# Performance work log

Measured on AMD Instinct MI355X. Metric: run time of the kernel, lower is better.

The kernel has to match this reference:

```python
"""Hybrid decoder block with parallel head groups (Hymba-style integration).

Each layer does the following.
  h = RMSNorm(x)
  [B, C, xa | q, k, v] = h @ W_in          (one combined input projection)
  group A (short gated conv): ya = B * causal_dwconv3(C * xa), then a per-group RMSNorm
  group B (differential attention, rotary on q/k): yb = subLN(softmax(q1 k1^T) - lam * softmax(q2 k2^T)) V * (1 - lam_init)
  x = x + concat([ya, yb]) @ W_out          (one output projection)
  x = x + W_down( silu(g) * u ),  [g, u] = causal_dwconv3(RMSNorm(x) @ W_up) + b
The output is RMSNorm(x) after DEPTH layers.

Inputs: x (BATCH, SEQ, D_MODEL) float32, plus per-layer parameters stacked on a leading DEPTH axis.
Output: (BATCH, SEQ, D_MODEL).
"""
import math
import jax, jax.numpy as jnp
from jax import lax

D_MODEL = 1024
BATCH = 16
SEQ = 2048
DEPTH = 1

MIX_WIDTH = D_MODEL
CONV_WIDTH = MIX_WIDTH // 2
SHORT_CONV_K = 3
ATTN_WIDTH = MIX_WIDTH - CONV_WIDTH
ATTN_HALF_DIM = 64
ATTN_V_DIM = 2 * ATTN_HALF_DIM
ATTN_HEADS = ATTN_WIDTH // ATTN_V_DIM
QK_WIDTH = ATTN_HEADS * 2 * ATTN_HALF_DIM
IN_WIDTH = 3 * CONV_WIDTH + 2 * QK_WIDTH + ATTN_WIDTH
D_FF = 256 * ((int(8 * D_MODEL / 3) + 255) // 256)
FFN_CONV_K = 3
ROPE_THETA = 10000.0
NORM_EPS = 1e-6
SUBLN_EPS = 1e-5
Q_BLOCK = 128


def rmsnorm(x, g, eps=NORM_EPS):
    xf = x.astype(jnp.float32)
    y = xf * lax.rsqrt(jnp.mean(xf * xf, axis=-1, keepdims=True) + eps)
    return (y * g.astype(jnp.float32)).astype(x.dtype)


def causal_dwconv(u, w):
    k = w.shape[0]
    s = u.shape[1]
    up = jnp.pad(u, ((0, 0), (k - 1, 0), (0, 0)))
    y = up[:, 0:s] * w[0]
    for j in range(1, k):
        y = y + up[:, j:j + s] * w[j]
    return y


def rope_tables(seq, dim):
    inv = ROPE_THETA ** (-jnp.arange(0, dim, 2, dtype=jnp.float32) / dim)
    ang = jnp.arange(seq, dtype=jnp.float32)[:, None] * inv[None, :]
    return jnp.cos(ang), jnp.sin(ang)


def apply_rope(x, cos, sin):
    half = x.shape[-1] // 2
    xf = x.astype(jnp.float32)
    x1, x2 = xf[..., :half], xf[..., half:]
    c = cos[None, :, None, :]
    s = sin[None, :, None, :]
    return jnp.concatenate([x1 * c - x2 * s, x2 * c + x1 * s], axis=-1).astype(x.dtype)


def diff_attention(q, k, v, lam, subln_g, lambda_init):
    b, s = q.shape[0], q.shape[1]
    q = q * (ATTN_HALF_DIM ** -0.5)
    outs = []
    for i in range(s // Q_BLOCK):
        s0 = i * Q_BLOCK
        e = s0 + Q_BLOCK
        qb = q[:, s0:e]
        kb = k[:, :e]
        vb = v[:, :e]
        sc = jnp.einsum('bqhd,bkhd->bhqk', qb, kb).astype(jnp.float32)
        mask = (s0 + jnp.arange(Q_BLOCK))[:, None] >= jnp.arange(e)[None, :]
        sc = jnp.where(mask[None, None], sc, -jnp.inf)
        p = jax.nn.softmax(sc, axis=-1).reshape(b, ATTN_HEADS, 2, Q_BLOCK, e)
        a = p[:, :, 0] - lam * p[:, :, 1]
        outs.append(jnp.einsum('bhqk,bkhe->bqhe', a.astype(vb.dtype), vb))
    o = jnp.concatenate(outs, axis=1)
    o = rmsnorm(o, subln_g, SUBLN_EPS) * (1.0 - lambda_init)
    return o.reshape(b, s, ATTN_HEADS * ATTN_V_DIM)


def setup_inputs(seed: int = 0) -> dict:
    key = jax.random.key(seed)
    ks = jax.random.split(key, 18)
    f32 = jnp.float32
    nrm = lambda k, shape, scale: jax.random.normal(k, shape, f32) * scale
    return {
        "x": nrm(ks[0], (BATCH, SEQ, D_MODEL), 1.0),
        "norm1_g": 1.0 + nrm(ks[1], (DEPTH, D_MODEL), 0.02),
        "w_in": nrm(ks[2], (DEPTH, D_MODEL, IN_WIDTH), D_MODEL ** -0.5),
        "short_conv_w": nrm(ks[3], (DEPTH, SHORT_CONV_K, CONV_WIDTH), SHORT_CONV_K ** -0.5),
        "mix_a_norm_g": 1.0 + nrm(ks[4], (DEPTH, CONV_WIDTH), 0.02),
        "lambda_q1": nrm(ks[5], (DEPTH, ATTN_HALF_DIM), 0.1),
        "lambda_k1": nrm(ks[6], (DEPTH, ATTN_HALF_DIM), 0.1),
        "lambda_q2": nrm(ks[7], (DEPTH, ATTN_HALF_DIM), 0.1),
        "lambda_k2": nrm(ks[8], (DEPTH, ATTN_HALF_DIM), 0.1),
        "subln_g": 1.0 + nrm(ks[9], (DEPTH, ATTN_V_DIM), 0.02),
        "w_out": nrm(ks[10], (DEPTH, MIX_WIDTH, D_MODEL), MIX_WIDTH ** -0.5),
        "norm2_g": 1.0 + nrm(ks[11], (DEPTH, D_MODEL), 0.02),
        "w_up": nrm(ks[12], (DEPTH, D_MODEL, 2 * D_FF), D_MODEL ** -0.5),
        "ffn_conv_w": nrm(ks[13], (DEPTH, FFN_CONV_K, 2 * D_FF), FFN_CONV_K ** -0.5),
        "ffn_conv_b": nrm(ks[14], (DEPTH, 2 * D_FF), 0.01),
        "w_down": nrm(ks[15], (DEPTH, D_FF, D_MODEL), D_FF ** -0.5),
        "final_g": 1.0 + nrm(ks[16], (D_MODEL,), 0.02),
    }


def reference(x, norm1_g, w_in, short_conv_w, mix_a_norm_g, lambda_q1, lambda_k1,
              lambda_q2, lambda_k2, subln_g, w_out, norm2_g, w_up, ffn_conv_w,
              ffn_conv_b, w_down, final_g):
    b, s, _ = x.shape
    cos, sin = rope_tables(s, ATTN_HALF_DIM)
    c1 = CONV_WIDTH
    c2 = 2 * CONV_WIDTH
    c3 = 3 * CONV_WIDTH
    c4 = c3 + QK_WIDTH
    c5 = c4 + QK_WIDTH
    for l in range(DEPTH):
        lambda_init = 0.8 - 0.6 * math.exp(-0.3 * l)
        h = rmsnorm(x, norm1_g[l])
        proj = h @ w_in[l]
        gate_b = proj[..., 0:c1]
        gate_c = proj[..., c1:c2]
        xa = proj[..., c2:c3]
        q = proj[..., c3:c4].reshape(b, s, 2 * ATTN_HEADS, ATTN_HALF_DIM)
        k = proj[..., c4:c5].reshape(b, s, 2 * ATTN_HEADS, ATTN_HALF_DIM)
        v = proj[..., c5:].reshape(b, s, ATTN_HEADS, ATTN_V_DIM)
        ya = gate_b * causal_dwconv(gate_c * xa, short_conv_w[l])
        ya = rmsnorm(ya, mix_a_norm_g[l])
        q = apply_rope(q, cos, sin)
        k = apply_rope(k, cos, sin)
        lam = (jnp.exp(jnp.sum(lambda_q1[l].astype(jnp.float32) * lambda_k1[l].astype(jnp.float32)))
               - jnp.exp(jnp.sum(lambda_q2[l].astype(jnp.float32) * lambda_k2[l].astype(jnp.float32)))
               + lambda_init)
        yb = diff_attention(q, k, v, lam, subln_g[l], lambda_init)
        x = x + jnp.concatenate([ya, yb], axis=-1) @ w_out[l]
        h = rmsnorm(x, norm2_g[l])
        up = causal_dwconv(h @ w_up[l], ffn_conv_w[l]) + ffn_conv_b[l]
        g, u = up[..., :D_FF], up[..., D_FF:]
        x = x + (jax.nn.silu(g) * u) @ w_down[l]
    return rmsnorm(x, final_g)
```

## Files before the change

### kernel.hip

```cpp
#include <hip/hip_runtime.h>
#include <hip/hip_cooperative_groups.h>
#include <cstdio>
#include <cstdint>
#include <cmath>
namespace pg8 {
#define PG8_LAS __attribute__((address_space(3)))
typedef unsigned short bf16_t;
typedef short bf16x8 __attribute__((ext_vector_type(8)));
typedef float f32x4 __attribute__((ext_vector_type(4)));
typedef unsigned u32x4 __attribute__((ext_vector_type(4)));
constexpr int BM = 256, BK = 64, HALF = 128, HTB = HALF * BK * 2  , STAGE_BYTES = 8 * HTB, NXCD = 8, WGM = 8;

__host__ __device__ __forceinline__ int lds_byte(int r, int c) { const int st = (r >> 4) * 2 + (c >> 5), rr = r & 15, cc = c & 31, ob = rr * 64 + cc * 2; return st * 1024 + (ob ^ (((ob >> 9) & 1) << 5)); }
__host__ __device__ __forceinline__ void stage_rc(int b, int& R, int& C) { const int st = b / 1024, sb = b % 1024, swz = sb ^ (((sb >> 9) & 1) << 5); R = (st >> 1) * 16 + swz / 64; C = (st & 1) * 32 + (swz % 64) / 2; }
__host__ __device__ __forceinline__ int perm32(int rho) { const int n = rho >> 4, i = rho & 15; return 8 * (i >> 2) + 4 * n + (i & 3); }

struct Unit { int pm, pn; };
struct Gemm { const bf16_t* A; const bf16_t* Bt; int M, N, K; };

struct StaticOrder {
    int nM, nN, nwg, G, c;
    __host__ __device__ void init(int M, int N, int G_, int c_) { nM = M / BM; nN = N / BM; nwg = nM * nN; G = G_; c = c_; }
    __host__ __device__ bool next(int i, Unit& u) const {
        const long L = (long)i * G + c; if (L >= nwg) return false;
        int wgid = (int)L; { const int q = nwg / NXCD, r = nwg % NXCD, xcd = wgid % NXCD, off = wgid / NXCD; wgid = (xcd < r ? xcd * (q + 1) : r * (q + 1) + (xcd - r) * q) + off; }
        const int nig = WGM * nN, gid = wgid / nig, fm = gid * WGM, gsz = (nM - fm) < WGM ? (nM - fm) : WGM;
        u.pm = fm + ((wgid % nig) % gsz); u.pn = (wgid % nig) / gsz; return true;
    }
    __device__ __forceinline__ void a_ready(const Unit&) const {}
    __device__ __forceinline__ void done(const Unit&) const {}
};

__device__ __forceinline__ unsigned cvt_pk_bf16(float lo, float hi) { unsigned r; asm volatile("v_cvt_pk_bf16_f32 %0, %1, %2" : "=v"(r) : "v"(lo), "v"(hi)); return r; }
typedef float f32x2 __attribute__((ext_vector_type(2)));
typedef unsigned u32x2 __attribute__((ext_vector_type(2)));
__device__ __forceinline__ float dpp_ror1(float v) { return __builtin_bit_cast(float, __builtin_amdgcn_update_dpp(0, __builtin_bit_cast(int, v), 0x121, 0xf, 0xf, false)); }
__device__ __forceinline__ float dpp_ror2(float v) { return __builtin_bit_cast(float, __builtin_amdgcn_update_dpp(0, __builtin_bit_cast(int, v), 0x122, 0xf, 0xf, false)); }

struct EpiProj {
    static constexpr bool PERM = true, AFTER_DRAIN = false;
    bf16_t* O; const float* rs; const float* cosT; const float* sinT; float qscale;
    __device__ __forceinline__ void operator()(f32x4 (&acc)[2][2][4][2], const Unit& u, int wr, int wc, int fr, int fq) const {
        asm volatile("" : "+v"(fr), "+v"(fq));
        const int row0 = u.pm * BM + wr * 64 + fr, col0 = u.pn * BM + wc * 32 + 8 * fq;
        const bool rope = (u.pn >= 6 && u.pn < 10); const float sc = (u.pn == 6 || u.pn == 7) ? qscale : 1.f;
        const int i0 = (wc & 1) * 16 + 4 * fq;
#pragma unroll
        for (int ai = 0; ai < 2; ++ai)
#pragma unroll
            for (int m = 0; m < 4; ++m) { const int row = row0 + ai * HALF + m * 16; const float r = rs[row]; bf16_t* rowp = O + (size_t)row * 3072 + col0;
                f32x4 cs = (f32x4){1.f, 1.f, 1.f, 1.f}, sn = (f32x4){0.f, 0.f, 0.f, 0.f};
                if (rope) { const int pos = row & 2047; cs = *(const f32x4*)(cosT + pos * 32 + i0); sn = *(const f32x4*)(sinT + pos * 32 + i0); cs = cs * sc; sn = sn * sc; }
#pragma unroll
                for (int bj = 0; bj < 2; ++bj) { f32x4 v0 = acc[ai][bj][m][0] * r, v1 = acc[ai][bj][m][1] * r;
                    if (rope) { const f32x4 a0 = v0, a1 = v1;
                        v0[0] = a0[0] * cs[0] - a0[1] * sn[0]; v0[1] = a0[1] * cs[0] + a0[0] * sn[0]; v0[2] = a0[2] * cs[1] - a0[3] * sn[1]; v0[3] = a0[3] * cs[1] + a0[2] * sn[1];
                        v1[0] = a1[0] * cs[2] - a1[1] * sn[2]; v1[1] = a1[1] * cs[2] + a1[0] * sn[2]; v1[2] = a1[2] * cs[3] - a1[3] * sn[3]; v1[3] = a1[3] * cs[3] + a1[2] * sn[3]; }
                    u32x4 w; w.x = cvt_pk_bf16(v0[0], v0[1]); w.y = cvt_pk_bf16(v0[2], v0[3]); w.z = cvt_pk_bf16(v1[0], v1[1]); w.w = cvt_pk_bf16(v1[2], v1[3]);
                    *(u32x4*)(rowp + bj * HALF) = w; } }
    }
};

template <bool WITH_BF16> struct EpiRes {
    static constexpr bool PERM = true, AFTER_DRAIN = false;
    const float* base; float* out; bf16_t* xb; float* ss;
    __device__ __forceinline__ void operator()(f32x4 (&acc)[2][2][4][2], const Unit& u, int wr, int wc, int fr, int fq) const {
        asm volatile("" : "+v"(fr), "+v"(fq));
        const int row0 = u.pm * BM + wr * 64 + fr, col0 = u.pn * BM + wc * 32 + 8 * fq;
#pragma unroll
        for (int ai = 0; ai < 2; ++ai)
#pragma unroll
            for (int m = 0; m < 4; ++m) { const int row = row0 + ai * HALF + m * 16; const size_t off = (size_t)row * 1024 + col0; float s = 0.f;
#pragma unroll
                for (int bj = 0; bj < 2; ++bj) { const f32x4 b0 = *(const f32x4*)(base + off + bj * HALF), b1 = *(const f32x4*)(base + off + bj * HALF + 4);
                    const f32x4 o0 = b0 + acc[ai][bj][m][0], o1 = b1 + acc[ai][bj][m][1];
                    *(f32x4*)(out + off + bj * HALF) = o0; *(f32x4*)(out + off + bj * HALF + 4) = o1;
                    s += (o0[0] * o0[0] + o0[1] * o0[1]) + (o0[2] * o0[2] + o0[3] * o0[3]); s += (o1[0] * o1[0] + o1[1] * o1[1]) + (o1[2] * o1[2] + o1[3] * o1[3]);
                    if (WITH_BF16) { u32x4 w; w.x = cvt_pk_bf16(o0[0], o0[1]); w.y = cvt_pk_bf16(o0[2], o0[3]); w.z = cvt_pk_bf16(o1[0], o1[1]); w.w = cvt_pk_bf16(o1[2], o1[3]); *(u32x4*)(xb + off + bj * HALF) = w; } }
                s += __shfl_xor(s, 16); s += __shfl_xor(s, 32);
                if (fq == 0) ss[(size_t)row * 16 + u.pn * 4 + wc] = s;
                if (m & 1) asm volatile("" ::: "memory"); }
    }
};

struct EpiUp {
    static constexpr bool PERM = true, AFTER_DRAIN = false;
    bf16_t* act; const float* ss2; const float* cw; const float* cb; float* hb; PG8_LAS float* halo;
    __device__ __forceinline__ void operator()(f32x4 (&acc)[2][2][4][2], const Unit& u, int wr, int wc, int fr, int fq) const {
        asm volatile("" : "+v"(fr), "+v"(fq));
        const int rowt = wr * 64 + fr, cit = wc * 32 + 8 * fq;
#pragma unroll
        for (int ai = 0; ai < 2; ++ai)
#pragma unroll
            for (int m = 0; m < 4; ++m) { const int row = u.pm * BM + ai * HALF + rowt + m * 16;
                const f32x4 a = *(const f32x4*)(ss2 + (size_t)row * 16 + 4 * fq);
                float s = (a[0] + a[1]) + (a[2] + a[3]); s += __shfl_xor(s, 16); s += __shfl_xor(s, 32);
                const float r = 1.0f / sqrtf(s * (1.0f / 1024.0f) + 1e-6f);
#pragma unroll
                for (int bj = 0; bj < 2; ++bj)
#pragma unroll
                    for (int n = 0; n < 2; ++n) acc[ai][bj][m][n] = acc[ai][bj][m][n] * r;
                if (m & 1) asm volatile("" ::: "memory"); }
        if (fr >= 14) {
#pragma unroll
            for (int ai = 0; ai < 2; ++ai)
#pragma unroll
                for (int bj = 0; bj < 2; ++bj)
#pragma unroll
                    for (int n = 0; n < 2; ++n) *(PG8_LAS f32x4*)(halo + (((2 * ai + wr) * 2 + (fr - 14)) * 256 + bj * HALF + cit + 4 * n)) = acc[ai][bj][3][n];
        }
        if (wr == 0 && fr < 2) {
#pragma unroll
            for (int bj = 0; bj < 2; ++bj)
#pragma unroll
                for (int n = 0; n < 2; ++n) *(f32x4*)(hb + ((size_t)(u.pm * 4 + fr) * 5632 + u.pn * BM + bj * HALF + cit + 4 * n)) = acc[0][bj][0][n];
        }
        if (wr == 1 && fr >= 14) {
#pragma unroll
            for (int bj = 0; bj < 2; ++bj)
#pragma unroll
                for (int n = 0; n < 2; ++n) *(f32x4*)(hb + ((size_t)(u.pm * 4 + 2 + (fr - 14)) * 5632 + u.pn * BM + bj * HALF + cit + 4 * n)) = acc[1][bj][3][n];
        }
        asm volatile("s_waitcnt lgkmcnt(0)" ::: "memory"); __builtin_amdgcn_s_barrier(); asm volatile("" ::: "memory");
#pragma unroll
        for (int n = 0; n < 2; ++n) {
            const int jc = u.pn * HALF + cit + 4 * n;
            const f32x4 wg0 = *(const f32x4*)(cw + jc), wg1 = *(const f32x4*)(cw + 5632 + jc), wg2 = *(const f32x4*)(cw + 2 * 5632 + jc), bg = *(const f32x4*)(cb + jc);
            const f32x4 wu0 = *(const f32x4*)(cw + 2816 + jc), wu1 = *(const f32x4*)(cw + 5632 + 2816 + jc), wu2 = *(const f32x4*)(cw + 2 * 5632 + 2816 + jc), bu = *(const f32x4*)(cb + 2816 + jc);
#pragma unroll
            for (int ai = 0; ai < 2; ++ai) {
                const int k = 2 * ai + wr;
                f32x4 pg = (f32x4){0.f, 0.f, 0.f, 0.f}, pu = (f32x4){0.f, 0.f, 0.f, 0.f};
                if (k > 0) { pg = *(const PG8_LAS f32x4*)(halo + (((k - 1) * 2 + (fr & 1)) * 256 + cit + 4 * n)); pu = *(const PG8_LAS f32x4*)(halo + (((k - 1) * 2 + (fr & 1)) * 256 + HALF + cit + 4 * n)); }
#pragma unroll
                for (int m = 0; m < 4; ++m) {
                    const f32x4 cg = acc[ai][0][m][n], cu = acc[ai][1][m][n]; f32x4 o;
#pragma unroll
                    for (int e = 0; e < 4; ++e) {
                        const float a1 = dpp_ror1(pg[e]), a2 = dpp_ror2(pg[e]), c1 = dpp_ror1(cg[e]), c2 = dpp_ror2(cg[e]);
                        const float p1 = fr == 0 ? a1 : c1, p2 = fr < 2 ? a2 : c2;
                        const float G = wg2[e] * cg[e] + wg1[e] * p1 + wg0[e] * p2 + bg[e];
                        const float d1 = dpp_ror1(pu[e]), d2 = dpp_ror2(pu[e]), e1 = dpp_ror1(cu[e]), e2 = dpp_ror2(cu[e]);
                        const float q1 = fr == 0 ? d1 : e1, q2 = fr < 2 ? d2 : e2;
                        const float U = wu2[e] * cu[e] + wu1[e] * q1 + wu0[e] * q2 + bu[e];
                        const float sg = __builtin_amdgcn_rcpf(1.0f + __builtin_amdgcn_exp2f(-1.4426950408889634f * G));
                        o[e] = G * sg * U;
                    }
                    u32x2 w; w.x = cvt_pk_bf16(o[0], o[1]); w.y = cvt_pk_bf16(o[2], o[3]);
                    *(u32x2*)(act + (size_t)(u.pm * BM + ai * HALF + rowt + m * 16) * 2816 + jc) = w;
                    pg = cg; pu = cu;
                    asm volatile("" ::: "memory");
                }
            }
        }
    }
};

template <class Epi, class Sched, bool ALIGN_EPI = false, bool SP2 = false>
__device__ __forceinline__ void gemm_phase(PG8_LAS unsigned char* lds, const Gemm g, const Sched& S, const Epi& E) {
    int tid_ = threadIdx.x; asm volatile("" : "+v"(tid_));
    const int tid = tid_, wid = __builtin_amdgcn_readfirstlane(tid >> 6), lane = tid & 63, wr = wid >> 2, wc = wid & 3, fr = lane & 15, fq = lane >> 4;
    const int K = g.K, nt = K / BK;
    unsigned voffA[2], voffB[2];
#pragma unroll
    for (int i = 0; i < 2; ++i) { int R, C; stage_rc(tid * 16 + i * 8192, R, C); const int Rb = Epi::PERM ? ((R & ~31) + perm32(R & 31)) : R;
        voffA[i] = (unsigned)(R * K + C) * 2u; voffB[i] = (unsigned)(Rb * K + C) * 2u; }
    const size_t kstep = (size_t)(BK * 2);
    const size_t hstep = (size_t)HALF * K * 2;
    const size_t tstep = 2 * hstep;
    const unsigned ldsw = (unsigned)wid * 1024u;
    const int aoff = lds_byte(wr * 64 + fr, fq * 8), boff = lds_byte(wc * 32 + fr, fq * 8);
#define PG8_SA(b, h) (((b) * 2 + (h)) * HTB)
#define PG8_SB(b, h) ((4 + (b) * 2 + (h)) * HTB)
#define PG8_STAGE(bufoff, gbase, voff) do { _Pragma("unroll") for (int _i = 0; _i < 2; ++_i) \
        __builtin_amdgcn_global_load_lds((const unsigned*)((const char*)(gbase) + (voff)[_i]), (PG8_LAS unsigned*)(lds + (bufoff) + ldsw + _i * 8192), 16, 0, 0); } while (0)
#define PG8_LDA(dst, b, h) do { _Pragma("unroll") for (int m = 0; m < 4; ++m) _Pragma("unroll") for (int k = 0; k < 2; ++k) dst[m][k] = *(const PG8_LAS bf16x8*)(lds + PG8_SA(b, h) + aoff + m * 2048 + k * 1024); } while (0)
#define PG8_LDB(dst, b, h) do { _Pragma("unroll") for (int n = 0; n < 2; ++n) _Pragma("unroll") for (int k = 0; k < 2; ++k) dst[n][k] = *(const PG8_LAS bf16x8*)(lds + PG8_SB(b, h) + boff + n * 2048 + k * 1024); } while (0)
#define PG8_MMA(ai, bj, At, Bt) do { __builtin_amdgcn_s_setprio(1); _Pragma("unroll") for (int m = 0; m < 4; ++m) _Pragma("unroll") for (int n = 0; n < 2; ++n) _Pragma("unroll") for (int k = 0; k < 2; ++k) \
        acc[ai][bj][m][n] = __builtin_amdgcn_mfma_f32_16x16x32_bf16(Bt[n][k], At[m][k], acc[ai][bj][m][n], 0, 0, 0); __builtin_amdgcn_s_setprio(0); } while (0)
#define PG8_WAIT_V(n) asm volatile("s_waitcnt vmcnt(" #n ")" ::: "memory")
#define PG8_WAIT_L(n) asm volatile("s_waitcnt lgkmcnt(" #n ")" ::: "memory")
#define PG8_BAR __builtin_amdgcn_s_barrier()
#define PG8_SCHED __builtin_amdgcn_sched_barrier(0)
    Unit cur, nxt; int ui = 0;
    if (!S.next(0, cur)) return;
    f32x4 acc[2][2][4][2];
#pragma unroll
    for (int a = 0; a < 2; ++a)
#pragma unroll
        for (int b = 0; b < 2; ++b)
#pragma unroll
            for (int m = 0; m < 4; ++m)
#pragma unroll
                for (int n = 0; n < 2; ++n) acc[a][b][m][n] = (f32x4){0.f, 0.f, 0.f, 0.f};
    bf16x8 At[4][2], B0[2][2], B1[2][2];
    const char* cA = (const char*)g.A + (size_t)cur.pm * tstep; const char* cB = (const char*)g.Bt + (size_t)cur.pn * tstep;
    S.a_ready(cur);
    if constexpr (SP2) {
        PG8_STAGE(PG8_SB(0, 0), cB, voffB); PG8_STAGE(PG8_SB(0, 1), cB + hstep, voffB); PG8_STAGE(PG8_SA(0, 0), cA, voffA); PG8_STAGE(PG8_SA(0, 1), cA + hstep, voffA);
        if (wr == 1) PG8_BAR;
        PG8_WAIT_V(2); PG8_BAR;
        PG8_STAGE(PG8_SB(1, 0), cB + kstep, voffB); PG8_STAGE(PG8_SA(1, 0), cA + kstep, voffA); PG8_STAGE(PG8_SB(1, 1), cB + hstep + kstep, voffB);
        PG8_WAIT_V(6); PG8_BAR;
    } else {
        PG8_STAGE(PG8_SB(0, 0), cB, voffB); PG8_STAGE(PG8_SA(0, 0), cA, voffA); PG8_STAGE(PG8_SB(0, 1), cB + hstep, voffB); PG8_STAGE(PG8_SA(0, 1), cA + hstep, voffA);
        if (wr == 1) PG8_BAR;
        PG8_WAIT_V(4); PG8_BAR;
        PG8_STAGE(PG8_SB(1, 0), cB + kstep, voffB); PG8_STAGE(PG8_SA(1, 0), cA + kstep, voffA); PG8_STAGE(PG8_SB(1, 1), cB + hstep + kstep, voffB);
        PG8_WAIT_V(6); PG8_BAR;
    }
    for (;;) {
        const bool has_next = S.next(ui + 1, nxt);
        const char* nA = has_next ? (const char*)g.A + (size_t)nxt.pm * tstep : cA; const char* nB = has_next ? (const char*)g.Bt + (size_t)nxt.pn * tstep : cB;
        for (int t = 0; t < nt; t += 2) {
            const bool last = (t == nt - 2);
            const char* a1 = cA + (size_t)(t + 1) * kstep;
            const char* a2 = last ? nA : cA + (size_t)(t + 2) * kstep; const char* b2 = last ? nB : cB + (size_t)(t + 2) * kstep;
            const char* a3 = a2 + kstep; const char* b3 = b2 + kstep;
            if (last && has_next) S.a_ready(nxt);
            if constexpr (SP2) {
            PG8_LDB(B0, 0, 0); PG8_LDB(B1, 0, 1); PG8_SCHED; PG8_LDA(At, 0, 0); PG8_STAGE(PG8_SA(1, 1), a1 + hstep, voffA);
            PG8_WAIT_V(8); PG8_WAIT_L(0); PG8_BAR; PG8_MMA(0, 0, At, B0); PG8_MMA(0, 1, At, B1); PG8_BAR; PG8_SCHED;
            PG8_LDA(At, 0, 1); PG8_STAGE(PG8_SB(0, 0), b2, voffB); PG8_STAGE(PG8_SB(0, 1), b2 + hstep, voffB); PG8_STAGE(PG8_SA(0, 0), a2, voffA);
            PG8_WAIT_V(8); PG8_WAIT_L(0); PG8_BAR; PG8_MMA(1, 0, At, B0); PG8_MMA(1, 1, At, B1); PG8_BAR; PG8_SCHED;
            PG8_LDB(B0, 1, 0); PG8_LDB(B1, 1, 1); PG8_SCHED; PG8_LDA(At, 1, 0); PG8_STAGE(PG8_SA(0, 1), a2 + hstep, voffA);
            PG8_WAIT_V(8); PG8_WAIT_L(0); PG8_BAR; PG8_MMA(0, 0, At, B0); PG8_MMA(0, 1, At, B1); PG8_BAR; PG8_SCHED;
            PG8_LDA(At, 1, 1); PG8_STAGE(PG8_SB(1, 0), b3, voffB); PG8_STAGE(PG8_SB(1, 1), b3 + hstep, voffB); PG8_STAGE(PG8_SA(1, 0), a3, voffA);
            PG8_WAIT_V(8); PG8_WAIT_L(0); PG8_BAR; PG8_MMA(1, 0, At, B0); PG8_MMA(1, 1, At, B1); PG8_BAR; PG8_SCHED;
            } else {
            PG8_LDB(B0, 0, 0); PG8_SCHED; PG8_LDA(At, 0, 0); PG8_STAGE(PG8_SA(1, 1), a1 + hstep, voffA);
            PG8_WAIT_L(8); PG8_BAR; PG8_WAIT_L(0); PG8_MMA(0, 0, At, B0); PG8_BAR; PG8_SCHED;
            PG8_LDB(B1, 0, 1); PG8_STAGE(PG8_SB(0, 0), b2, voffB);
            PG8_BAR; PG8_WAIT_L(0); PG8_MMA(0, 1, At, B1); PG8_BAR;
            PG8_LDA(At, 0, 1); PG8_STAGE(PG8_SA(0, 0), a2, voffA);
// ... 300 lines not shown
constexpr size_t WS_PROJ = 240 * MiB;
constexpr size_t WS_ACT = 240 * MiB;
constexpr size_t WS_END = 432 * MiB;
constexpr int RING_BYTES = 131072, MISC_OFF = RING_BYTES + 64, HALO_OFF = RING_BYTES + 512, LDS_BYTES = 147456;

#define GAS __attribute__((address_space(1)))
#define LAS __attribute__((address_space(3)))
typedef unsigned short bf16;
typedef unsigned v4u __attribute__((ext_vector_type(4)));
typedef float f32x4 __attribute__((ext_vector_type(4)));
#define LDS_WAIT() asm volatile("s_waitcnt lgkmcnt(0)" ::: "memory")
typedef GAS unsigned gu32;
#define RLX_AGENT __ATOMIC_RELAXED, __HIP_MEMORY_SCOPE_AGENT
#define XB_TMO      128
#define XB_XCNT(j)  (256  + 64 * (j))
#define XB_XSUB(j)  (1280 + 64 * (j))
#define XB_XGEN(j)  (2304 + 64 * (j))
#define XB_TOP      3328
#define XB_TOPGEN   3392
#define XCD_BAR_WORDS 3456
#define XB_SPIN_CAP (1u << 18)

__device__ __forceinline__ unsigned xb_ld(unsigned* p)              { return __hip_atomic_load(p, __ATOMIC_RELAXED, __HIP_MEMORY_SCOPE_AGENT); }
__device__ __forceinline__ unsigned xb_add(unsigned* p, unsigned v) { return __hip_atomic_fetch_add(p, v, __ATOMIC_RELAXED, __HIP_MEMORY_SCOPE_AGENT); }
__device__ __forceinline__ unsigned xb_xcc_id() { return (unsigned)__builtin_amdgcn_s_getreg((3 << 11) | 20) & 0xFu; }
#define XB_SPIN(cond, bar) do { unsigned _sp = 0; while (cond) { __builtin_amdgcn_s_sleep(1); \
    if ((++_sp & 255u) == 0u) { if (xb_ld(&(bar)[XB_TMO])) break; if (_sp > XB_SPIN_CAP) { atomicAdd(&(bar)[XB_TMO], 1u); break; } } } } while (0)

struct XcdBarrier {
    unsigned* bar; unsigned x;
    volatile LAS unsigned* st;
};

__device__ __forceinline__ XcdBarrier xcd_barrier_post(unsigned* bar, volatile LAS unsigned* st) {
    XcdBarrier b; b.bar = bar; b.x = xb_xcc_id(); b.st = st;
    if (threadIdx.x == 0) (void)xb_add(&bar[XB_XCNT(b.x)], 1u);
    return b;
}
__device__ __forceinline__ void xcd_barrier_complete(unsigned* bar, unsigned x, unsigned& nloc, unsigned& nx) {
    const unsigned G = gridDim.x * gridDim.y * gridDim.z;
    unsigned sum, cnt, mine, sp = 0u;
    for (;;) {
        sum = 0u; cnt = 0u; mine = 0u;
#pragma unroll
        for (unsigned j = 0; j < 16; ++j) { const unsigned c = xb_ld(&bar[XB_XCNT(j)]); sum += c; cnt += (c > 0u) ? 1u : 0u; mine = (j == x) ? c : mine; }
        if (sum == G) break;
        __builtin_amdgcn_s_sleep(1);
        if ((++sp & 255u) == 0u) { if (xb_ld(&bar[XB_TMO])) break; if (sp > XB_SPIN_CAP) { atomicAdd(&bar[XB_TMO], 1u); break; } }
    }
    nloc = mine > 0u ? mine : 1u; nx = cnt > 0u ? cnt : 1u;
}

__device__ __forceinline__ void xcd_barrier(const XcdBarrier& b) {
    asm volatile("s_waitcnt vmcnt(0)" ::: "memory");
    __syncthreads();
    if (threadIdx.x == 0) {
        unsigned* bar = b.bar;
        __builtin_amdgcn_s_waitcnt(0);
        unsigned nloc = b.st[0], nx = b.st[1];
        if (nloc == 0u) { xcd_barrier_complete(bar, b.x, nloc, nx); b.st[0] = nloc; b.st[1] = nx; }
        const unsigned old = xb_add(&bar[XB_XSUB(b.x)], 1u);
        const unsigned gen = old / nloc;
        if (old + 1u == (gen + 1u) * nloc) {
            __builtin_amdgcn_fence(__ATOMIC_RELEASE, "agent");
            asm volatile("s_waitcnt vmcnt(0)" ::: "memory");
            const unsigned og = xb_add(&bar[XB_TOP], 1u);
            const unsigned tg = og / nx;
            if (og + 1u == (tg + 1u) * nx) xb_add(&bar[XB_TOPGEN], 1u);
            else XB_SPIN(xb_ld(&bar[XB_TOPGEN]) == tg, bar);
            __builtin_amdgcn_fence(__ATOMIC_ACQUIRE, "agent");
            xb_add(&bar[XB_XGEN(b.x)], 1u);
            asm volatile("s_waitcnt vmcnt(0)" ::: "memory");
        } else {
            XB_SPIN(xb_ld(&bar[XB_XGEN(b.x)]) == gen, bar);
            __builtin_amdgcn_fence(__ATOMIC_ACQUIRE, "agent");
            asm volatile("s_waitcnt vmcnt(0)" ::: "memory");
        }
    }
    __syncthreads();
}

__device__ __forceinline__ unsigned f2bf(float f) { unsigned u = __builtin_bit_cast(unsigned, f); return (u + 0x7fffu + ((u >> 16) & 1u)) >> 16; }
__device__ __forceinline__ unsigned pk2(float lo, float hi) { return f2bf(lo) | (f2bf(hi) << 16); }
__device__ __forceinline__ float bflo(unsigned w) { return __builtin_bit_cast(float, w << 16); }
__device__ __forceinline__ float bfhi(unsigned w) { return __builtin_bit_cast(float, w & 0xffff0000u); }
__device__ __forceinline__ float wave_sum(float v) {
#pragma unroll
    for (int o = 1; o < 64; o <<= 1) v += __shfl_xor(v, o);
    return v;
}
template <int MODE> __device__ __forceinline__ int rowmap(int n) {
    if (MODE == 0) return n;
    if (MODE == 1) {
        if (n < QOFF || n >= VOFF) return n;
        const int d = n & 63; return (n & ~63) + ((d & 31) << 1) + (d >> 5);
    }
    const int u = n >= FF ? 1 : 0; const int j = u ? n - FF : n;
    return ((j >> 7) << 8) + (u << 7) + (j & 127);
}
template <int MODE> __device__ __forceinline__ void p0_transpose_item(const float* W, int K, int N, bf16* WT, const float* gain, LAS float* scr, int item, int lane) {
    const int nblk = N / 32, kb = item / nblk, nb = item % nblk, k0 = 64 * kb, n0 = 32 * nb;
#pragma unroll 8
    for (int i = 0; i < 32; ++i) { const int kk = 2 * i + (lane >> 5); float w = W[(size_t)(k0 + kk) * N + n0 + (lane & 31)]; if (gain) w *= gain[k0 + kk]; scr[kk * 33 + (lane & 31)] = w; }
    LDS_WAIT(); asm volatile("" ::: "memory");
    const int c = lane & 7;
#pragma unroll
    for (int j = 0; j < 4; ++j) { const int n = (lane >> 3) + 8 * j; const LAS float* s = scr + (8 * c) * 33 + n;
        v4u o; o.x = pk2(s[0 * 33], s[1 * 33]); o.y = pk2(s[2 * 33], s[3 * 33]); o.z = pk2(s[4 * 33], s[5 * 33]); o.w = pk2(s[6 * 33], s[7 * 33]);
        *(GAS v4u*)(WT + (size_t)rowmap<MODE>(n0 + n) * K + k0 + 8 * c) = o; }
    LDS_WAIT(); asm volatile("" ::: "memory");
}

struct Args { const float* in[17]; float* out; unsigned char* ws; };
__global__ void __launch_bounds__(NWAVES * 64, 2) mega_fwd(Args args) {
    extern __shared__ __attribute__((aligned(16))) unsigned char lds[];
    cg::grid_group grid = cg::this_grid();
    LAS unsigned char* ldsl = (LAS unsigned char*)lds;
    if (threadIdx.x < 16) ((LAS unsigned*)(ldsl + MISC_OFF))[threadIdx.x] = 0u;
    __syncthreads();
    (void)xcd_barrier_post((unsigned*)(args.ws + WS_CTL), (volatile LAS unsigned*)(ldsl + MISC_OFF));
#define GRID_BAR() do { XcdBarrier bar_; bar_.bar = (unsigned*)(args.ws + WS_CTL); bar_.x = xb_xcc_id(); bar_.st = (volatile LAS unsigned*)(ldsl + MISC_OFF); xcd_barrier(bar_); } while (0)
#define PHASE_VARS \
    unsigned char* ws = args.ws; int bx = blockIdx.x; int tid = threadIdx.x; asm volatile("" : "+s"(ws), "+s"(bx), "+v"(tid)); \
    const int lane = tid & 63, wave = __builtin_amdgcn_readfirstlane(tid >> 6); const int G = gridDim.x; \
    const int vcu = (G % 8 == 0) ? (bx % 8) * (G / 8) + bx / 8 : bx;       \
    const int gw = vcu * NWAVES + wave, NGW = G * NWAVES; \
    const float* x = args.in[0]; float* out = args.out; \
    bf16 *Win_t = (bf16*)(ws + WS_WIN), *Wout_t = (bf16*)(ws + WS_WOUT), *Wup_t = (bf16*)(ws + WS_WUP), *Wdn_t = (bf16*)(ws + WS_WDN); \
    float *cosT = (float*)(ws + WS_ROPE), *sinT = cosT + SEQ * 32; \
    float *RS1 = (float*)(ws + WS_RS1), *SS2 = (float*)(ws + WS_SS2), *SS3 = (float*)(ws + WS_SS3), *HB = (float*)(ws + WS_HB); \
    bf16 *XB = (bf16*)(ws + WS_XB), *OB = (bf16*)(ws + WS_O), *YB = (bf16*)(ws + WS_Y), *PROJ = (bf16*)(ws + WS_PROJ), *ACT = (bf16*)(ws + WS_ACT); \
    (void)lane; (void)wave; (void)vcu; (void)gw; (void)NGW; (void)x; (void)out; (void)Win_t; (void)Wout_t; (void)Wup_t; (void)Wdn_t; (void)cosT; (void)sinT; (void)RS1; (void)SS2; (void)SS3; (void)HB; (void)XB; (void)OB; (void)YB; (void)PROJ; (void)ACT;

#ifndef SKIP_P0
#pragma unroll 1
    for (int rep_ = 0; rep_ < REP_P0; ++rep_) {
        PHASE_VARS
        LAS float* scr = (LAS float*)(ldsl + wave * 16384);
        constexpr int I_IN = (D / 64) * (NIN / 32), I_OUT = (D / 64) * (D / 32), I_UP = (D / 64) * (NUP / 32), I_DN = (FF / 64) * (D / 32);
        constexpr int NITEMS = I_IN + I_OUT + I_UP + I_DN;
        for (int it = gw; it < NITEMS; it += NGW) {
            int r = it;
            if (r < I_IN) { p0_transpose_item<1>(args.in[2], D, NIN, Win_t, args.in[1], scr, r, lane); continue; } r -= I_IN;
            if (r < I_OUT) { p0_transpose_item<0>(args.in[10], D, D, Wout_t, nullptr, scr, r, lane); continue; } r -= I_OUT;
            if (r < I_UP) { p0_transpose_item<2>(args.in[12], D, NUP, Wup_t, args.in[11], scr, r, lane); continue; } r -= I_UP;
            p0_transpose_item<0>(args.in[15], FF, D, Wdn_t, nullptr, scr, r, lane);
        }
        for (int idx = bx * (NWAVES * 64) + tid; idx < SEQ * 32; idx += G * NWAVES * 64) {
            const int pos = idx >> 5, i = idx & 31;
            const float inv = (float)pow(10000.0, -(double)(2 * i) / 64.0);
            const float ang = (float)pos * inv;
            cosT[idx] = (float)cos((double)ang); sinT[idx] = (float)sin((double)ang);
        }
        for (int m = gw; m < M; m += NGW) {
            const GAS f32x4* xr = (const GAS f32x4*)(x + (size_t)m * D) + lane;
            f32x4 v[4]; float s = 0.f;
#pragma unroll
            for (int j = 0; j < 4; ++j) { v[j] = xr[64 * j]; s += (v[j].x * v[j].x + v[j].y * v[j].y) + (v[j].z * v[j].z + v[j].w * v[j].w); }
            s = wave_sum(s);
            if (lane == 0) RS1[m] = 1.0f / sqrtf(s * (1.0f / D) + NORM_EPS);
            GAS unsigned long long* o8 = (GAS unsigned long long*)(XB + (size_t)m * D) + lane;
#pragma unroll
            for (int j = 0; j < 4; ++j) o8[64 * j] = (unsigned long long)pk2(v[j].x, v[j].y) | ((unsigned long long)pk2(v[j].z, v[j].w) << 32);
        }
    }
#endif
    for (int rs_ = 0; rs_ < REP_SYNC; ++rs_) GRID_BAR();
    if (args.ws == nullptr) grid.sync();

#ifndef SKIP_P1
#pragma unroll 1
    for (int rep_ = 0; rep_ < REP_P1; ++rep_) {
        PHASE_VARS
        pg8::Gemm g{XB, Win_t, M, NIN, D}; pg8::StaticOrder S; S.init(M, NIN, G, bx);
        pg8::EpiProj E{PROJ, RS1, cosT, sinT, attn_body::C2};
        pg8::gemm_phase<pg8::EpiProj, pg8::StaticOrder, true, true>(ldsl, g, S, E);
    }
#endif
    for (int rs_ = 0; rs_ < REP_SYNC; ++rs_) GRID_BAR();

#ifndef SKIP_P2
#pragma unroll 1
    for (int rep_ = 0; rep_ < REP_P2; ++rep_) {
        PHASE_VARS
#ifndef SKIP_P2A
        const float* scw = args.in[3]; const float* gA = args.in[4];
        for (int ch = gw; ch < M / 16; ch += NGW) {
            const int t0 = ch * 16, c0 = lane * 8;
            float w0[8], w1[8], w2[8], ga[8], z1[8], z2[8];
#pragma unroll
            for (int e = 0; e < 8; ++e) { w0[e] = scw[c0 + e]; w1[e] = scw[CWID + c0 + e]; w2[e] = scw[2 * CWID + c0 + e]; ga[e] = gA[c0 + e]; z1[e] = 0.f; z2[e] = 0.f; }
            if ((t0 & (SEQ - 1)) != 0) {
                const v4u c1 = *(const v4u*)(PROJ + (size_t)(t0 - 1) * NIN + CWID + c0), a1 = *(const v4u*)(PROJ + (size_t)(t0 - 1) * NIN + 2 * CWID + c0);
                const v4u c2 = *(const v4u*)(PROJ + (size_t)(t0 - 2) * NIN + CWID + c0), a2 = *(const v4u*)(PROJ + (size_t)(t0 - 2) * NIN + 2 * CWID + c0);
#pragma unroll
                for (int e = 0; e < 4; ++e) { z1[2 * e] = bflo(c1[e]) * bflo(a1[e]); z1[2 * e + 1] = bfhi(c1[e]) * bfhi(a1[e]); z2[2 * e] = bflo(c2[e]) * bflo(a2[e]); z2[2 * e + 1] = bfhi(c2[e]) * bfhi(a2[e]); }
            }
            for (int r = 0; r < 16; ++r) {
                const size_t ro = (size_t)(t0 + r) * NIN + c0;
                const v4u gb = *(const v4u*)(PROJ + ro), gc = *(const v4u*)(PROJ + ro + CWID), xa = *(const v4u*)(PROJ + ro + 2 * CWID);
                float z0[8], ya[8]; float s = 0.f;
#pragma unroll
                for (int e = 0; e < 4; ++e) { z0[2 * e] = bflo(gc[e]) * bflo(xa[e]); z0[2 * e + 1] = bfhi(gc[e]) * bfhi(xa[e]); }
#pragma unroll
                for (int e = 0; e < 8; ++e) { const float gbe = (e & 1) ? bfhi(gb[e >> 1]) : bflo(gb[e >> 1]); ya[e] = gbe * (w0[e] * z2[e] + w1[e] * z1[e] + w2[e] * z0[e]); s += ya[e] * ya[e]; z2[e] = z1[e]; z1[e] = z0[e]; }
                s = wave_sum(s);
                const float rstd = 1.0f / sqrtf(s * (1.0f / CWID) + NORM_EPS);
                v4u o;
#pragma unroll
                for (int e = 0; e < 4; ++e) o[e] = pk2(ya[2 * e] * rstd * ga[2 * e], ya[2 * e + 1] * rstd * ga[2 * e + 1]);
                *(v4u*)(YB + (size_t)(t0 + r) * D + c0) = o;
            }
        }
#endif
#pragma unroll 1
        for (int sp = vcu; sp < BATCH * 4 * 4; sp += G) {
            const int b = sp >> 4, ih = (sp >> 2) & 3, s4 = sp & 3;
#pragma unroll 1
            for (int it = 0; it < 8; ++it) {
                const int qb = it < 4 ? s4 : 7 - s4;
                {
                    const int h = 2 * ih + ((it >> 1) & 1), j = it & 1;
                    attn_body::attn_unit<8>(b, qb, (const attn_body::bf16*)(PROJ + QOFF + h * 64), (const attn_body::bf16*)(PROJ + KOFF + h * 64),
                                            (const attn_body::bf16*)(PROJ + VOFF + ih * 128 + j * 64), (attn_body::bf16*)(OB + h * 128 + j * 64), (char*)lds);
                }
                if ((it & 3) != 3) continue;
                const float *lq1 = args.in[5], *lk1 = args.in[6], *lq2 = args.in[7], *lk2 = args.in[8], *sgp = args.in[9];
                asm volatile("" : "+s"(lq1), "+s"(lk1), "+s"(lq2), "+s"(lk2), "+s"(sgp));
                int ln = threadIdx.x & 63; asm volatile("" : "+v"(ln));
                float lam;
                { const float a = lq1[ln] * lk1[ln], bq = lq2[ln] * lk2[ln];
                  lam = expf(wave_sum(a)) - expf(wave_sum(bq)) + LAMBDA_INIT; }
                asm volatile("s_waitcnt vmcnt(0)" ::: "memory");
                const size_t rbase = (size_t)b * SEQ + qb * 256 + wave * 32;
                const int cb = (ln & 15) * 8;
                float gs[8];
#pragma unroll
                for (int e = 0; e < 8; ++e) gs[e] = sgp[cb + e] * (1.0f - LAMBDA_INIT);
                for (int ps = 0; ps < 8; ++ps) {
                    const size_t row = rbase + ps * 4 + (ln >> 4);
                    const v4u o1 = *(const v4u*)(OB + row * D + (2 * ih) * 128 + cb), o2 = *(const v4u*)(OB + row * D + (2 * ih + 1) * 128 + cb);
                    float dv[8]; float s = 0.f;
#pragma unroll
                    for (int e = 0; e < 4; ++e) { dv[2 * e] = bflo(o1[e]) - lam * bflo(o2[e]); dv[2 * e + 1] = bfhi(o1[e]) - lam * bfhi(o2[e]); }
#pragma unroll
                    for (int e = 0; e < 8; ++e) s += dv[e] * dv[e];
                    s += __shfl_xor(s, 1); s += __shfl_xor(s, 2); s += __shfl_xor(s, 4); s += __shfl_xor(s, 8);
                    const float rstd = 1.0f / sqrtf(s * (1.0f / 128.0f) + SUBLN_EPS);
                    v4u o;
#pragma unroll
                    for (int e = 0; e < 4; ++e) o[e] = pk2(dv[2 * e] * rstd * gs[2 * e], dv[2 * e + 1] * rstd * gs[2 * e + 1]);
                    *(v4u*)(YB + row * D + CWID + ih * 128 + cb) = o;
                }
            }
        }
    }
#endif
    for (int rs_ = 0; rs_ < REP_SYNC; ++rs_) GRID_BAR();

#ifndef SKIP_P3
#pragma unroll 1
    for (int rep_ = 0; rep_ < REP_P3; ++rep_) {
        PHASE_VARS
        pg8::Gemm g{YB, Wout_t, M, D, D}; pg8::StaticOrder S; S.init(M, D, G, bx);
        pg8::EpiRes<true> E{x, out, XB, SS2};
        pg8::gemm_phase<pg8::EpiRes<true>, pg8::StaticOrder, true, true>(ldsl, g, S, E);
    }
#endif
    for (int rs_ = 0; rs_ < REP_SYNC; ++rs_) GRID_BAR();

#ifndef SKIP_P4
#pragma unroll 1
    for (int rep_ = 0; rep_ < REP_P4; ++rep_) {
        PHASE_VARS
        pg8::Gemm g{XB, Wup_t, M, NUP, D}; pg8::StaticOrder S; S.init(M, NUP, G, bx);
        pg8::EpiUp E{ACT, SS2, args.in[13], args.in[14], HB, (LAS float*)(ldsl + HALO_OFF)};
        pg8::gemm_phase<pg8::EpiUp, pg8::StaticOrder, true, true>(ldsl, g, S, E);
    }
#endif
    for (int rs_ = 0; rs_ < REP_SYNC; ++rs_) GRID_BAR();

#ifndef SKIP_P4B
    {
        PHASE_VARS
        const float* cw = args.in[13]; const float* cbv = args.in[14];
        constexpr int NFIX = 112 * 2 * (FF / 4);
        for (int idx = bx * (NWAVES * 64) + tid; idx < NFIX; idx += G * NWAVES * 64) {
            const int c4 = idx % (FF / 4), rr = (idx / (FF / 4)) & 1, pmi = idx / (2 * (FF / 4));
            const int pm = (pmi / 7) * 8 + 1 + (pmi % 7), j = c4 * 4, hc = ((j >> 7) << 8) + (j & 127);
            const float* H = HB + (size_t)pm * 4 * NUP; const float* Hp = HB + (size_t)(pm - 1) * 4 * NUP;
            f32x4 o;
            f32x4 upv[2];
#pragma unroll
            for (int uu = 0; uu < 2; ++uu) {
                const int hcc = hc + uu * 128, jw = j + uu * FF;
                const f32x4 R0 = *(const f32x4*)(H + hcc), R1 = *(const f32x4*)(H + NUP + hcc), P2 = *(const f32x4*)(Hp + 2 * NUP + hcc), P1 = *(const f32x4*)(Hp + 3 * NUP + hcc);
                const f32x4 k0 = *(const f32x4*)(cw + jw), k1 = *(const f32x4*)(cw + NUP + jw), k2 = *(const f32x4*)(cw + 2 * NUP + jw), bb = *(const f32x4*)(cbv + jw);
                const f32x4 cur = rr ? R1 : R0, p1 = rr ? R0 : P1, p2 = rr ? P1 : P2;
                upv[uu] = k2 * cur + k1 * p1 + k0 * p2 + bb;
            }
#pragma unroll
            for (int e = 0; e < 4; ++e) { const float Gv = upv[0][e]; o[e] = Gv * __builtin_amdgcn_rcpf(1.0f + __builtin_amdgcn_exp2f(-1.4426950408889634f * Gv)) * upv[1][e]; }
            unsigned long long w = (unsigned long long)pk2(o[0], o[1]) | ((unsigned long long)pk2(o[2], o[3]) << 32);
            *(unsigned long long*)(ACT + (size_t)(pm * 256 + rr) * FF + j) = w;
        }
    }
#endif
    for (int rs_ = 0; rs_ < REP_SYNC; ++rs_) GRID_BAR();

#ifndef SKIP_P5
    {
        PHASE_VARS
        pg8::Gemm g{ACT, Wdn_t, M, D, FF}; pg8::StaticOrder S; S.init(M, D, G, bx);
        pg8::EpiRes<false> E{out, out, nullptr, SS3};
        pg8::gemm_phase<pg8::EpiRes<false>, pg8::StaticOrder, true, true>(ldsl, g, S, E);
    }
#endif
    for (int rs_ = 0; rs_ < REP_SYNC; ++rs_) GRID_BAR();

#ifndef SKIP_P6
    {
        PHASE_VARS
        const float* fg = args.in[16];
        f32x4 gv[4];
#pragma unroll
        for (int j = 0; j < 4; ++j) gv[j] = *((const f32x4*)fg + lane + 64 * j);
        for (int m = gw; m < M; m += NGW) {
            const f32x4* p = (const f32x4*)(SS3 + (size_t)m * 16);
            const f32x4 a = p[0], b = p[1], c = p[2], d = p[3];
            const float s = (((a[0] + a[1]) + (a[2] + a[3])) + ((b[0] + b[1]) + (b[2] + b[3]))) + (((c[0] + c[1]) + (c[2] + c[3])) + ((d[0] + d[1]) + (d[2] + d[3])));
            const float r = 1.0f / sqrtf(s * (1.0f / D) + NORM_EPS);
            f32x4* o = (f32x4*)(out + (size_t)m * D) + lane;
#pragma unroll
            for (int j = 0; j < 4; ++j) { const f32x4 v = o[64 * j]; o[64 * j] = v * r * gv[j]; }
        }
    }
#endif
}

extern "C" void kernel_launch(void* const* d_in, const int* in_sizes, int n_in, void* d_out, int out_size, void* d_ws, size_t ws_size, hipStream_t stream) {
    static int grid = 0;
    if (grid == 0) {
        if (n_in != 17 || in_sizes[0] != M * D || out_size != M * D || ws_size < WS_END) { fprintf(stderr, "kernel_launch: unexpected shapes (n_in %d, in0 %d, out %d, ws %zu); nothing launched\n", n_in, n_in > 0 ? in_sizes[0] : -1, out_size, ws_size); grid = -1; return; }
        int dev = 0, cus = 0, per_cu = 0;
        if (hipGetDevice(&dev) != hipSuccess || hipDeviceGetAttribute(&cus, hipDeviceAttributeMultiprocessorCount, dev) != hipSuccess) { fprintf(stderr, "kernel_launch: device query failed\n"); grid = -1; return; }
        if (hipFuncSetAttribute((const void*)mega_fwd, hipFuncAttributeMaxDynamicSharedMemorySize, LDS_BYTES) != hipSuccess) { fprintf(stderr, "kernel_launch: hipFuncSetAttribute failed\n"); grid = -1; return; }
        if (hipOccupancyMaxActiveBlocksPerMultiprocessor(&per_cu, (const void*)mega_fwd, NWAVES * 64, LDS_BYTES) != hipSuccess || per_cu < 1) { fprintf(stderr, "kernel_launch: occupancy query says %d\n", per_cu); per_cu = 1; }
        (void)hipGetLastError();
        grid = cus * 1;
    }
    if (grid < 0) return;
    if (hipMemsetAsync((char*)d_ws + WS_CTL, 0, CTL_ZERO_BYTES, stream) != hipSuccess) { fprintf(stderr, "kernel_launch: hipMemsetAsync failed\n"); return; }
    Args a{};
    for (int i = 0; i < 17; ++i) a.in[i] = (const float*)d_in[i];
    a.out = (float*)d_out; a.ws = (unsigned char*)d_ws;
    void* kargs[] = {&a};
    hipError_t e = hipLaunchCooperativeKernel((const void*)mega_fwd, dim3(grid), dim3(NWAVES * 64), kargs, LDS_BYTES, stream);
    if (e != hipSuccess) fprintf(stderr, "kernel_launch: cooperative launch failed: %s (grid %d)\n", hipGetErrorString(e), grid);
}
```

Measured before the change: 1.283 ms.

## Keep residual stream in bf16 between phases and batch residual loads

The residual after the attention output projection is no longer written as fp32 to out. The bf16 copy XB is updated in place, and the down-projection epilogue reads that bf16 residual instead of the fp32 one, writing fp32 only at the end. Residual loads are hoisted into a batch per half-tile, and the initial norm pass loads four rows per wave with nontemporal loads. This cuts fp32 residual traffic, at the cost of rounding the residual stream to bf16, which can shift accuracy.

```diff
diff --git a/kernel.hip b/kernel.hip
--- a/kernel.hip
+++ b/kernel.hip
@@ -61,25 +61,32 @@
     }
 };
 
-template <bool WITH_BF16> struct EpiRes {
+__device__ __forceinline__ float bf_lo(unsigned w) { return __builtin_bit_cast(float, w << 16); }
+__device__ __forceinline__ float bf_hi(unsigned w) { return __builtin_bit_cast(float, w & 0xffff0000u); }
+template <bool F32OUT> struct EpiRes {
     static constexpr bool PERM = true, AFTER_DRAIN = false;
-    const float* base; float* out; bf16_t* xb; float* ss;
+    bf16_t* xb; float* out; float* ss;
     __device__ __forceinline__ void operator()(f32x4 (&acc)[2][2][4][2], const Unit& u, int wr, int wc, int fr, int fq) const {
         asm volatile("" : "+v"(fr), "+v"(fq));
         const int row0 = u.pm * BM + wr * 64 + fr, col0 = u.pn * BM + wc * 32 + 8 * fq;
 #pragma unroll
-        for (int ai = 0; ai < 2; ++ai)
+        for (int ai = 0; ai < 2; ++ai) {
+            u32x4 bv[4][2];
+#pragma unroll
+            for (int m = 0; m < 4; ++m)
+#pragma unroll
+                for (int bj = 0; bj < 2; ++bj) bv[m][bj] = *(const u32x4*)(xb + (size_t)(row0 + ai * HALF + m * 16) * 1024 + col0 + bj * HALF);
 #pragma unroll
             for (int m = 0; m < 4; ++m) { const int row = row0 + ai * HALF + m * 16; const size_t off = (size_t)row * 1024 + col0; float s = 0.f;
 #pragma unroll
-                for (int bj = 0; bj < 2; ++bj) { const f32x4 b0 = *(const f32x4*)(base + off + bj * HALF), b1 = *(const f32x4*)(base + off + bj * HALF + 4);
-                    const f32x4 o0 = b0 + acc[ai][bj][m][0], o1 = b1 + acc[ai][bj][m][1];
-                    *(f32x4*)(out + off + bj * HALF) = o0; *(f32x4*)(out + off + bj * HALF + 4) = o1;
+                for (int bj = 0; bj < 2; ++bj) { const u32x4 b = bv[m][bj];
+                    const f32x4 o0 = (f32x4){bf_lo(b.x), bf_hi(b.x), bf_lo(b.y), bf_hi(b.y)} + acc[ai][bj][m][0], o1 = (f32x4){bf_lo(b.z), bf_hi(b.z), bf_lo(b.w), bf_hi(b.w)} + acc[ai][bj][m][1];
                     s += (o0[0] * o0[0] + o0[1] * o0[1]) + (o0[2] * o0[2] + o0[3] * o0[3]); s += (o1[0] * o1[0] + o1[1] * o1[1]) + (o1[2] * o1[2] + o1[3] * o1[3]);
-                    if (WITH_BF16) { u32x4 w; w.x = cvt_pk_bf16(o0[0], o0[1]); w.y = cvt_pk_bf16(o0[2], o0[3]); w.z = cvt_pk_bf16(o1[0], o1[1]); w.w = cvt_pk_bf16(o1[2], o1[3]); *(u32x4*)(xb + off + bj * HALF) = w; } }
+                    if (F32OUT) { *(f32x4*)(out + off + bj * HALF) = o0; *(f32x4*)(out + off + bj * HALF + 4) = o1; }
+                    else { u32x4 w; w.x = cvt_pk_bf16(o0[0], o0[1]); w.y = cvt_pk_bf16(o0[2], o0[3]); w.z = cvt_pk_bf16(o1[0], o1[1]); w.w = cvt_pk_bf16(o1[2], o1[3]); *(u32x4*)(xb + off + bj * HALF) = w; } }
                 s += __shfl_xor(s, 16); s += __shfl_xor(s, 32);
-                if (fq == 0) ss[(size_t)row * 16 + u.pn * 4 + wc] = s;
-                if (m & 1) asm volatile("" ::: "memory"); }
+                if (fq == 0) ss[(size_t)row * 16 + u.pn * 4 + wc] = s; }
+            asm volatile("" ::: "memory"); }
     }
 };
 
@@ -686,16 +693,21 @@
             const float ang = (float)pos * inv;
             cosT[idx] = (float)cos((double)ang); sinT[idx] = (float)sin((double)ang);
         }
-        for (int m = gw; m < M; m += NGW) {
-            const GAS f32x4* xr = (const GAS f32x4*)(x + (size_t)m * D) + lane;
-            f32x4 v[4]; float s = 0.f;
-#pragma unroll
-            for (int j = 0; j < 4; ++j) { v[j] = xr[64 * j]; s += (v[j].x * v[j].x + v[j].y * v[j].y) + (v[j].z * v[j].z + v[j].w * v[j].w); }
-            s = wave_sum(s);
-            if (lane == 0) RS1[m] = 1.0f / sqrtf(s * (1.0f / D) + NORM_EPS);
-            GAS unsigned long long* o8 = (GAS unsigned long long*)(XB + (size_t)m * D) + lane;
-#pragma unroll
-            for (int j = 0; j < 4; ++j) o8[64 * j] = (unsigned long long)pk2(v[j].x, v[j].y) | ((unsigned long long)pk2(v[j].z, v[j].w) << 32);
+        for (int m0 = gw * 4; m0 < M; m0 += NGW * 4) {
+            f32x4 v[4][4];
+#pragma unroll
+            for (int q = 0; q < 4; ++q) { const GAS f32x4* xr = (const GAS f32x4*)(x + (size_t)(m0 + q) * D) + lane;
+#pragma unroll
+                for (int j = 0; j < 4; ++j) v[q][j] = __builtin_nontemporal_load(xr + 64 * j); }
+#pragma unroll
+            for (int q = 0; q < 4; ++q) { float s = 0.f;
+#pragma unroll
+                for (int j = 0; j < 4; ++j) s += (v[q][j].x * v[q][j].x + v[q][j].y * v[q][j].y) + (v[q][j].z * v[q][j].z + v[q][j].w * v[q][j].w);
+                s = wave_sum(s);
+                if (lane == 0) RS1[m0 + q] = 1.0f / sqrtf(s * (1.0f / D) + NORM_EPS);
+                GAS unsigned long long* o8 = (GAS unsigned long long*)(XB + (size_t)(m0 + q) * D) + lane;
+#pragma unroll
+                for (int j = 0; j < 4; ++j) o8[64 * j] = (unsigned long long)pk2(v[q][j].x, v[q][j].y) | ((unsigned long long)pk2(v[q][j].z, v[q][j].w) << 32); }
         }
     }
 #endif
@@ -797,8 +809,8 @@
     for (int rep_ = 0; rep_ < REP_P3; ++rep_) {
         PHASE_VARS
         pg8::Gemm g{YB, Wout_t, M, D, D}; pg8::StaticOrder S; S.init(M, D, G, bx);
-        pg8::EpiRes<true> E{x, out, XB, SS2};
-        pg8::gemm_phase<pg8::EpiRes<true>, pg8::StaticOrder, true, true>(ldsl, g, S, E);
+        pg8::EpiRes<false> E{XB, nullptr, SS2};
+        pg8::gemm_phase<pg8::EpiRes<false>, pg8::StaticOrder, true, true>(ldsl, g, S, E);
     }
 #endif
     for (int rs_ = 0; rs_ < REP_SYNC; ++rs_) GRID_BAR();
@@ -846,8 +858,8 @@
     {
         PHASE_VARS
         pg8::Gemm g{ACT, Wdn_t, M, D, FF}; pg8::StaticOrder S; S.init(M, D, G, bx);
-        pg8::EpiRes<false> E{out, out, nullptr, SS3};
-        pg8::gemm_phase<pg8::EpiRes<false>, pg8::StaticOrder, true, true>(ldsl, g, S, E);
+        pg8::EpiRes<true> E{XB, out, SS3};
+        pg8::gemm_phase<pg8::EpiRes<true>, pg8::StaticOrder, true, true>(ldsl, g, S, E);
     }
 #endif
     for (int rs_ = 0; rs_ < REP_SYNC; ++rs_) GRID_BAR();
```

After: 1.200 ms. -6.4%, faster.
